# Kernel optimization log

Measured on AMD Instinct MI355X. Metric: run time of the kernel, lower is better.

Reference implementation:

```python
"""Two-layer hybrid streaming-encoder trunk.

Layer 0 (even): pre-RMSNorm, then one combined input projection whose columns
are split between a Conformer convolution module (GLU, causal depthwise
conv31, LayerNorm over channels, swish) and a chunked gated linear attention
(GLA) with a low-rank data-dependent gate. The two outputs are concatenated
and passed through one output projection.
Layer 1 (odd): pre-RMSNorm, then forgetting attention (FoX) with QK-norm and
per-head forget gates, swept in 128-query blocks.
Each layer ends with a pre-RMSNorm PEER product-key expert-retrieval FFN.

Inputs: x (BATCH, SEQ, D_MODEL) float32 plus per-layer parameters.
Output: (BATCH, SEQ, D_MODEL).
"""
import jax
import jax.numpy as jnp
from jax import lax
import numpy as np

D_MODEL = 1024
BATCH = 4
SEQ = 8192
DEPTH = 2

CHUNK = 64
EPS = 1e-6
CONV_CH = D_MODEL // 2
CONV_WIDTH = 31
GLA_HEADS = 4
GLA_DK = D_MODEL // 16
GLA_DV = D_MODEL // 8
GLA_GATE_RANK = 16
GLA_GATE_TAU = 16.0
FOX_HEADS = 16
FOX_HD = D_MODEL // FOX_HEADS
Q_BLOCK = 128
PEER_HEADS = 8
PEER_NKEYS = 128
PEER_N = PEER_NKEYS * PEER_NKEYS
PEER_QDIM = 256
PEER_TOPK = 16
PEER_TOKEN_BLOCK = 128

EVEN_IN = 2 * CONV_CH + 2 * GLA_HEADS * GLA_DK + 2 * GLA_HEADS * GLA_DV + GLA_GATE_RANK
ODD_IN = 3 * FOX_HEADS * FOX_HD + FOX_HEADS


def rms_norm(x, g):
    xf = x.astype(jnp.float32)
    y = xf * lax.rsqrt(jnp.mean(xf * xf, axis=-1, keepdims=True) + EPS)
    return (y * g.astype(jnp.float32)).astype(x.dtype)


def layer_norm(x, g, b):
    xf = x.astype(jnp.float32)
    mu = jnp.mean(xf, axis=-1, keepdims=True)
    xc = xf - mu
    y = xc * lax.rsqrt(jnp.mean(xc * xc, axis=-1, keepdims=True) + EPS)
    return (y * g.astype(jnp.float32) + b.astype(jnp.float32)).astype(x.dtype)


def conformer_conv(val, gate, conv_w, conv_b, ln_g, ln_b):
    u = val * jax.nn.sigmoid(gate)
    w = conv_w.astype(u.dtype)[:, None, :]
    y = lax.conv_general_dilated(u, w, window_strides=(1,), padding=[(CONV_WIDTH - 1, 0)],
                                 dimension_numbers=('NWC', 'WIO', 'NWC'),
                                 feature_group_count=u.shape[-1])
    y = y + conv_b.astype(y.dtype)
    return jax.nn.silu(layer_norm(y, ln_g, ln_b))


def gla_chunked(q, k, v, log_a):
    B, S, H, dk = q.shape
    dv = v.shape[-1]
    n = S // CHUNK

    def to_chunks(t):
        return t.reshape(B, n, CHUNK, H, t.shape[-1]).transpose(1, 0, 3, 2, 4)

    qc, kc, vc, gc = to_chunks(q * (dk ** -0.5)), to_chunks(k), to_chunks(v), to_chunks(log_a)
    causal = jnp.tril(jnp.ones((CHUNK, CHUNK), dtype=bool))

    def step(state, inp):
        qi, ki, vi, gi = inp
        b = jnp.cumsum(gi, axis=2)
        b_last = b[:, :, -1:, :]
        o_inter = jnp.einsum('bhtk,bhkv->bhtv', qi * jnp.exp(b), state)
        diff = b[:, :, :, None, :] - b[:, :, None, :, :]
        decay = jnp.exp(jnp.where(causal[:, :, None], diff, -jnp.inf))
        attn = jnp.einsum('bhtk,bhsk,bhtsk->bhts', qi, ki, decay)
        o = o_inter + jnp.einsum('bhts,bhsv->bhtv', attn, vi)
        k_dec = ki * jnp.exp(b_last - b)
        new_state = state * jnp.exp(b_last[:, :, 0, :, None]) + jnp.einsum('bhsk,bhsv->bhkv', k_dec, vi)
        return new_state, o

    s0 = jnp.zeros((B, H, dk, dv), jnp.float32)
    _, o = lax.scan(step, s0, (qc, kc, vc, gc))
    return o.transpose(1, 0, 3, 2, 4).reshape(B, S, H, dv)


def even_mix(h, w_in, conv_w, conv_b, ln_g, ln_b, gate_w2, gate_b, gla_norm_g, w_out):
    B, S, _ = h.shape
    hk = GLA_HEADS * GLA_DK
    hv = GLA_HEADS * GLA_DV
    p = h @ w_in
    cuts = [int(c) for c in np.cumsum([CONV_CH, CONV_CH, hk, hk, hv, hv])]
    a_val, a_gate, q, k, v, r, glr = jnp.split(p, cuts, axis=-1)
    y_a = conformer_conv(a_val, a_gate, conv_w, conv_b, ln_g, ln_b)
    f32 = jnp.float32
    log_a = jax.nn.log_sigmoid((glr @ gate_w2 + gate_b).astype(f32)) / GLA_GATE_TAU
    o = gla_chunked(q.reshape(B, S, GLA_HEADS, GLA_DK).astype(f32),
                    k.reshape(B, S, GLA_HEADS, GLA_DK).astype(f32),
                    v.reshape(B, S, GLA_HEADS, GLA_DV).astype(f32),
                    log_a.reshape(B, S, GLA_HEADS, GLA_DK))
    o = rms_norm(o, gla_norm_g).reshape(B, S, hv).astype(h.dtype)
    y_b = o * jax.nn.silu(r)
    return jnp.concatenate([y_a, y_b], axis=-1) @ w_out


def fox_mix(h, w_in, fgate_b, q_g, k_g, w_out):
    B, S, _ = h.shape
    hd = FOX_HEADS * FOX_HD
    p = h @ w_in
    q, k, v, fz = jnp.split(p, [hd, 2 * hd, 3 * hd], axis=-1)
    q = rms_norm(q.reshape(B, S, FOX_HEADS, FOX_HD), q_g).transpose(0, 2, 1, 3)
    k = rms_norm(k.reshape(B, S, FOX_HEADS, FOX_HD), k_g).transpose(0, 2, 1, 3)
    v = v.reshape(B, S, FOX_HEADS, FOX_HD).transpose(0, 2, 1, 3)
    f32 = jnp.float32
    log_f = jax.nn.log_sigmoid(fz.astype(f32) + fgate_b.astype(f32))
    c = jnp.cumsum(log_f, axis=1).transpose(0, 2, 1)
    scale = FOX_HD ** -0.5
    pos = jnp.arange(S)
    outs = []
    for i in range(S // Q_BLOCK):
        lo, hi = i * Q_BLOCK, (i + 1) * Q_BLOCK
        logits = jnp.einsum('bhqd,bhkd->bhqk', q[:, :, lo:hi], k[:, :, :hi]).astype(f32) * scale
        logits = logits + c[:, :, lo:hi, None] - c[:, :, None, :hi]
        mask = pos[lo:hi, None] >= pos[None, :hi]
        probs = jax.nn.softmax(jnp.where(mask, logits, -jnp.inf), axis=-1)
        outs.append(jnp.einsum('bhqk,bhkd->bhqd', probs.astype(v.dtype), v[:, :, :hi]))
    o = jnp.concatenate(outs, axis=2).transpose(0, 2, 1, 3).reshape(B, S, hd)
    return o @ w_out


def peer_ffn(h, wq, keys, u, v):
    B, S, D = h.shape
    f32 = jnp.float32
    half = PEER_QDIM // 2
    q = (h @ wq).reshape(B, S, PEER_HEADS, 2, half).astype(f32)
    s1 = jnp.einsum('bshd,hnd->bshn', q[..., 0, :], keys[:, 0].astype(f32))
    s2 = jnp.einsum('bshd,hnd->bshn', q[..., 1, :], keys[:, 1].astype(f32))
    v1, i1 = lax.top_k(s1, PEER_TOPK)
    v2, i2 = lax.top_k(s2, PEER_TOPK)
    cand = (v1[..., :, None] + v2[..., None, :]).reshape(B, S, PEER_HEADS, PEER_TOPK * PEER_TOPK)
    sc, j = lax.top_k(cand, PEER_TOPK)
    e1 = jnp.take_along_axis(i1, j // PEER_TOPK, axis=-1)
    e2 = jnp.take_along_axis(i2, j % PEER_TOPK, axis=-1)
    experts = e1 * PEER_NKEYS + e2
    gates = jax.nn.softmax(sc, axis=-1)
    nb = (B * S) // PEER_TOKEN_BLOCK
    ne = PEER_HEADS * PEER_TOPK
    hb = h.reshape(nb, PEER_TOKEN_BLOCK, D)
    eb = experts.reshape(nb, PEER_TOKEN_BLOCK, ne)
    gb = gates.reshape(nb, PEER_TOKEN_BLOCK, ne).astype(h.dtype)

    def block(args):
        ht, et, gt = args
        act = jax.nn.gelu(jnp.einsum('td,ted->te', ht, u[et]), approximate=False)
        return jnp.einsum('te,ted->td', gt * act, v[et])

    out = lax.map(block, (hb, eb, gb))
    return out.reshape(B, S, D)


def setup_inputs(seed: int = 0) -> dict:
    key = jax.random.key(seed)
    ks = iter(jax.random.split(key, 32))
    n_even = (DEPTH + 1) // 2
    n_odd = DEPTH // 2
    f32 = jnp.float32
    D = D_MODEL

    def nrm(shape, scale):
        return jax.random.normal(next(ks), shape, f32) * scale

    def gain(shape):
        return 1.0 + 0.05 * jax.random.normal(next(ks), shape, f32)

    return {
        'x': nrm((BATCH, SEQ, D), 1.0),
        'ev_norm_mix': gain((n_even, D)),
        'ev_w_in': nrm((n_even, D, EVEN_IN), D ** -0.5),
        'ev_conv_w': nrm((n_even, CONV_WIDTH, CONV_CH), CONV_WIDTH ** -0.5),
        'ev_conv_b': nrm((n_even, CONV_CH), 0.02),
        'ev_conv_ln_g': gain((n_even, CONV_CH)),
        'ev_conv_ln_b': nrm((n_even, CONV_CH), 0.02),
        'ev_gate_w2': nrm((n_even, GLA_GATE_RANK, GLA_HEADS * GLA_DK), GLA_GATE_RANK ** -0.5),
        'ev_gate_b': nrm((n_even, GLA_HEADS * GLA_DK), 0.1),
        'ev_gla_norm_g': gain((n_even, GLA_DV)),
        'ev_w_out': nrm((n_even, CONV_CH + GLA_HEADS * GLA_DV, D), (CONV_CH + GLA_HEADS * GLA_DV) ** -0.5),
        'od_norm_mix': gain((n_odd, D)),
        'od_w_in': nrm((n_odd, D, ODD_IN), D ** -0.5),
        'od_fgate_b': jax.random.uniform(next(ks), (n_odd, FOX_HEADS), f32, minval=1.0, maxval=4.0),
        'od_q_norm_g': gain((n_odd, FOX_HD)),
        'od_k_norm_g': gain((n_odd, FOX_HD)),
        'od_w_out': nrm((n_odd, FOX_HEADS * FOX_HD, D), (FOX_HEADS * FOX_HD) ** -0.5),
        'ffn_norm': gain((DEPTH, D)),
        'peer_wq': nrm((DEPTH, D, PEER_HEADS * PEER_QDIM), D ** -0.5),
        'peer_keys': nrm((DEPTH, PEER_HEADS, 2, PEER_NKEYS, PEER_QDIM // 2), (PEER_QDIM // 2) ** -0.5),
        'peer_u': nrm((DEPTH, PEER_N, D), D ** -0.5),
        'peer_v': nrm((DEPTH, PEER_N, D), (PEER_HEADS * PEER_TOPK) ** -0.5),
    }


def reference(x, ev_norm_mix, ev_w_in, ev_conv_w, ev_conv_b, ev_conv_ln_g, ev_conv_ln_b,
              ev_gate_w2, ev_gate_b, ev_gla_norm_g, ev_w_out,
              od_norm_mix, od_w_in, od_fgate_b, od_q_norm_g, od_k_norm_g, od_w_out,
              ffn_norm, peer_wq, peer_keys, peer_u, peer_v):
    for layer in range(DEPTH):
        j = layer // 2
        if layer % 2 == 0:
            h = rms_norm(x, ev_norm_mix[j])
            x = x + even_mix(h, ev_w_in[j], ev_conv_w[j], ev_conv_b[j], ev_conv_ln_g[j], ev_conv_ln_b[j],
                             ev_gate_w2[j], ev_gate_b[j], ev_gla_norm_g[j], ev_w_out[j])
        else:
            h = rms_norm(x, od_norm_mix[j])
            x = x + fox_mix(h, od_w_in[j], od_fgate_b[j], od_q_norm_g[j], od_k_norm_g[j], od_w_out[j])
        h = rms_norm(x, ffn_norm[layer])
        x = x + peer_ffn(h, peer_wq[layer], peer_keys[layer], peer_u[layer], peer_v[layer])
    return x
```

## Files before the change

### kernel.hip

```cpp
#include <hip/hip_runtime.h>
#include <hip/hip_cooperative_groups.h>
#include <hip/hip_bf16.h>
#include <cstdio>
#include <cstdint>
#include <cmath>
namespace cg = cooperative_groups;
namespace pg8 {
#define PG8_LAS __attribute__((address_space(3)))
typedef unsigned short bf16_t;
typedef short bf16x8 __attribute__((ext_vector_type(8)));
typedef float f32x4 __attribute__((ext_vector_type(4)));
typedef unsigned u32x4 __attribute__((ext_vector_type(4)));
constexpr int BM = 256, BK = 64, HALF = 128, HTB = HALF * BK * 2  , STAGE_BYTES = 8 * HTB, NXCD = 8, WGM = 8;

__host__ __device__ __forceinline__ int lds_byte(int r, int c) { const int st = (r >> 4) * 2 + (c >> 5), rr = r & 15, cc = c & 31, ob = rr * 64 + cc * 2; return st * 1024 + (ob ^ (((ob >> 9) & 1) << 5)); }
__host__ __device__ __forceinline__ void stage_rc(int b, int& R, int& C) { const int st = b / 1024, sb = b % 1024, swz = sb ^ (((sb >> 9) & 1) << 5); R = (st >> 1) * 16 + swz / 64; C = (st & 1) * 32 + (swz % 64) / 2; }
__host__ __device__ __forceinline__ int perm32(int rho) { const int n = rho >> 4, i = rho & 15; return 8 * (i >> 2) + 4 * n + (i & 3); }

struct Unit { int pm, pn; };
struct Gemm { const bf16_t* A; const bf16_t* Bt; int M, N, K; };

struct StaticOrder {
    int nM, nN, nwg, G, c;
    __host__ __device__ void init(int M, int N, int G_, int c_) { nM = M / BM; nN = N / BM; nwg = nM * nN; G = G_; c = c_; }
// ... 1210 lines not shown
        CE_D(val[12],val[13]);
        CE_D(val[14],val[15]);
        { auto r_=__builtin_amdgcn_permlane32_swap(__float_as_uint(val[15]),__float_as_uint(val[15]),false,false); const float p_=__uint_as_float(hi?r_[0]:r_[1]); top[0]=fmaxf(val[0],p_); }
        { auto r_=__builtin_amdgcn_permlane32_swap(__float_as_uint(val[14]),__float_as_uint(val[14]),false,false); const float p_=__uint_as_float(hi?r_[0]:r_[1]); top[1]=fmaxf(val[1],p_); }
        { auto r_=__builtin_amdgcn_permlane32_swap(__float_as_uint(val[13]),__float_as_uint(val[13]),false,false); const float p_=__uint_as_float(hi?r_[0]:r_[1]); top[2]=fmaxf(val[2],p_); }
        { auto r_=__builtin_amdgcn_permlane32_swap(__float_as_uint(val[12]),__float_as_uint(val[12]),false,false); const float p_=__uint_as_float(hi?r_[0]:r_[1]); top[3]=fmaxf(val[3],p_); }
        { auto r_=__builtin_amdgcn_permlane32_swap(__float_as_uint(val[11]),__float_as_uint(val[11]),false,false); const float p_=__uint_as_float(hi?r_[0]:r_[1]); top[4]=fmaxf(val[4],p_); }
        { auto r_=__builtin_amdgcn_permlane32_swap(__float_as_uint(val[10]),__float_as_uint(val[10]),false,false); const float p_=__uint_as_float(hi?r_[0]:r_[1]); top[5]=fmaxf(val[5],p_); }
        { auto r_=__builtin_amdgcn_permlane32_swap(__float_as_uint(val[9]),__float_as_uint(val[9]),false,false); const float p_=__uint_as_float(hi?r_[0]:r_[1]); top[6]=fmaxf(val[6],p_); }
        { auto r_=__builtin_amdgcn_permlane32_swap(__float_as_uint(val[8]),__float_as_uint(val[8]),false,false); const float p_=__uint_as_float(hi?r_[0]:r_[1]); top[7]=fmaxf(val[7],p_); }
        { auto r_=__builtin_amdgcn_permlane32_swap(__float_as_uint(val[7]),__float_as_uint(val[7]),false,false); const float p_=__uint_as_float(hi?r_[0]:r_[1]); top[8]=fmaxf(val[8],p_); }
        { auto r_=__builtin_amdgcn_permlane32_swap(__float_as_uint(val[6]),__float_as_uint(val[6]),false,false); const float p_=__uint_as_float(hi?r_[0]:r_[1]); top[9]=fmaxf(val[9],p_); }
        { auto r_=__builtin_amdgcn_permlane32_swap(__float_as_uint(val[5]),__float_as_uint(val[5]),false,false); const float p_=__uint_as_float(hi?r_[0]:r_[1]); top[10]=fmaxf(val[10],p_); }
        { auto r_=__builtin_amdgcn_permlane32_swap(__float_as_uint(val[4]),__float_as_uint(val[4]),false,false); const float p_=__uint_as_float(hi?r_[0]:r_[1]); top[11]=fmaxf(val[11],p_); }
        { auto r_=__builtin_amdgcn_permlane32_swap(__float_as_uint(val[3]),__float_as_uint(val[3]),false,false); const float p_=__uint_as_float(hi?r_[0]:r_[1]); top[12]=fmaxf(val[12],p_); }
        { auto r_=__builtin_amdgcn_permlane32_swap(__float_as_uint(val[2]),__float_as_uint(val[2]),false,false); const float p_=__uint_as_float(hi?r_[0]:r_[1]); top[13]=fmaxf(val[13],p_); }
        { auto r_=__builtin_amdgcn_permlane32_swap(__float_as_uint(val[1]),__float_as_uint(val[1]),false,false); const float p_=__uint_as_float(hi?r_[0]:r_[1]); top[14]=fmaxf(val[14],p_); }
        { auto r_=__builtin_amdgcn_permlane32_swap(__float_as_uint(val[0]),__float_as_uint(val[0]),false,false); const float p_=__uint_as_float(hi?r_[0]:r_[1]); top[15]=fmaxf(val[15],p_); }
        CE_D(top[0],top[8]);
        CE_D(top[1],top[9]);
        CE_D(top[2],top[10]);
        CE_D(top[3],top[11]);
        CE_D(top[4],top[12]);
        CE_D(top[5],top[13]);
        CE_D(top[6],top[14]);
        CE_D(top[7],top[15]);
        CE_D(top[0],top[4]);
        CE_D(top[1],top[5]);
        CE_D(top[2],top[6]);
        CE_D(top[3],top[7]);
        CE_D(top[8],top[12]);
        CE_D(top[9],top[13]);
        CE_D(top[10],top[14]);
        CE_D(top[11],top[15]);
        CE_D(top[0],top[2]);
        CE_D(top[1],top[3]);
        CE_D(top[4],top[6]);
        CE_D(top[5],top[7]);
        CE_D(top[8],top[10]);
        CE_D(top[9],top[11]);
        CE_D(top[12],top[14]);
        CE_D(top[13],top[15]);
        CE_D(top[0],top[1]);
        CE_D(top[2],top[3]);
        CE_D(top[4],top[5]);
        CE_D(top[6],top[7]);
        CE_D(top[8],top[9]);
        CE_D(top[10],top[11]);
        CE_D(top[12],top[13]);
        CE_D(top[14],top[15]);
    }
#undef CE_D
}
template <class Sched> __device__ __forceinline__ void peer_topk(const bfu* PQ, const bfu* KEYS, unsigned short* EXP, float* GATE, LAS unsigned char* lds, const Sched& S) {
    const int tid = tid_fresh(), lane = tid & 63, wave = tid >> 6, r32 = lane & 31, hi = lane >> 5;
    const LAS unsigned char* kl0 = lds + r32 * TK_PITCH + 16 * hi;
    pg8::Unit un;
    for (int ui = 0; S.next(ui, un); ++ui) { const int h = un.pn;
        __syncthreads();
        { const bfu* src = KEYS + (size_t)h * 32768;
#pragma unroll
          for (int q = 0; q < 8; ++q) { const int c = tid + q * 512, row = c >> 4, piece = c & 15; *(LAS v4u*)(lds + row * TK_PITCH + piece * 16) = *(const v4u*)(src + (size_t)c * 8); } }
        __syncthreads();
    { const int tile = un.pm * 8 + wave; const int tok = tile * 32 + r32;

        float v1[16], v2[16];
        top16_of_scores(PQ + (size_t)tok * 2048 + h * 256 + 8 * hi, kl0, hi, v1);
        top16_of_scores(PQ + (size_t)tok * 2048 + h * 256 + 128 + 8 * hi, kl0 + 128 * TK_PITCH, hi, v2);
        float cand[25]; unsigned pay[25];
#define CAND(c, a0, b0, a1, b1) do { const float s_ = hi ? (v1[a1] + v2[b1]) : (v1[a0] + v2[b0]); const unsigned code_ = hi ? (unsigned)((a1) * 16 + (b1)) : (unsigned)((a0) * 16 + (b0)); \
        cand[c] = __uint_as_float((__float_as_uint(s_) & ~255u) | code_); \
        pay[c] = hi ? (((__float_as_uint(v1[a1]) & 127u) << 7) | (__float_as_uint(v2[b1]) & 127u)) : (((__float_as_uint(v1[a0]) & 127u) << 7) | (__float_as_uint(v2[b0]) & 127u)); } while (0)
    CAND(0, 0, 0, 0, 1);
    CAND(1, 0, 2, 0, 3);
    CAND(2, 0, 4, 0, 5);
    CAND(3, 0, 6, 0, 7);
    CAND(4, 0, 8, 0, 9);
    CAND(5, 0, 10, 0, 11);
    CAND(6, 0, 12, 0, 13);
    CAND(7, 0, 14, 0, 15);
    CAND(8, 1, 0, 1, 1);
    CAND(9, 1, 2, 1, 3);
    CAND(10, 1, 4, 1, 5);
    CAND(11, 1, 6, 1, 7);
    CAND(12, 2, 0, 2, 1);
    CAND(13, 2, 2, 2, 3);
    CAND(14, 2, 4, 3, 0);
    CAND(15, 3, 1, 3, 2);
    CAND(16, 3, 3, 4, 0);
    CAND(17, 4, 1, 4, 2);
    CAND(18, 5, 0, 5, 1);
    CAND(19, 6, 0, 6, 1);
    CAND(20, 7, 0, 7, 1);
    CAND(21, 8, 0, 9, 0);
    CAND(22, 10, 0, 11, 0);
    CAND(23, 12, 0, 13, 0);
    CAND(24, 14, 0, 15, 0);
#undef CAND
        float sc[16]; unsigned ex[16];
#pragma unroll
        for (int i = 0; i < 16; ++i) { float m = cand[0];
#pragma unroll
            for (int j = 1; j < 25; ++j) m = fmaxf(m, cand[j]);
            m = pair_max(m); unsigned pl = 0u;
#pragma unroll
            for (int j = 0; j < 25; ++j) { const bool eq = (cand[j] == m); pl = eq ? pay[j] : pl; cand[j] = eq ? -INFINITY : cand[j]; }
            { auto rr = __builtin_amdgcn_permlane32_swap(pl, pl, false, false); pl = rr[0] | rr[1]; }
            sc[i] = m; ex[i] = pl; }
        float z = 0.f; const float scmax = sc[0];
#pragma unroll
        for (int i = 0; i < 16; ++i) { sc[i] = __expf(sc[i] - scmax); z += sc[i]; }
        const float rz = 1.0f / z;
        if (hi == 0) { v4u o0, o1; o0.x = ex[0] | (ex[1] << 16); o0.y = ex[2] | (ex[3] << 16); o0.z = ex[4] | (ex[5] << 16); o0.w = ex[6] | (ex[7] << 16);
            o1.x = ex[8] | (ex[9] << 16); o1.y = ex[10] | (ex[11] << 16); o1.z = ex[12] | (ex[13] << 16); o1.w = ex[14] | (ex[15] << 16);
            v4u* d = (v4u*)(EXP + (size_t)tok * 128 + h * 16); d[0] = o0; d[1] = o1; }
        else { f32x4* d = (f32x4*)(GATE + (size_t)tok * 128 + h * 16);
#pragma unroll
            for (int q = 0; q < 4; ++q) d[q] = (f32x4){sc[4 * q] * rz, sc[4 * q + 1] * rz, sc[4 * q + 2] * rz, sc[4 * q + 3] * rz}; } } }
}
#ifndef DBG_CUMSUM_REP
#define DBG_CUMSUM_REP 1
#endif
#ifndef DBG_GATHER_REP
#define DBG_GATHER_REP 1
#endif
__device__ __forceinline__ float gelu_erf(float x) { return 0.5f * x * (1.0f + erff(x * 0.70710678118654752f)); }
__device__ __forceinline__ float row16_sum(float v) {
    v += __builtin_bit_cast(float, __builtin_amdgcn_update_dpp(0, __builtin_bit_cast(int, v), 0x128, 0xf, 0xf, false));
    v += __builtin_bit_cast(float, __builtin_amdgcn_update_dpp(0, __builtin_bit_cast(int, v), 0x124, 0xf, 0xf, false));
    v += __builtin_bit_cast(float, __builtin_amdgcn_update_dpp(0, __builtin_bit_cast(int, v), 0x122, 0xf, 0xf, false));
    v += __builtin_bit_cast(float, __builtin_amdgcn_update_dpp(0, __builtin_bit_cast(int, v), 0x121, 0xf, 0xf, false));
    return v;
}
__device__ __forceinline__ float ub0(unsigned w) { return (float)(w & 0xffu); }
__device__ __forceinline__ float ub1(unsigned w) { return (float)((w >> 8) & 0xffu); }
__device__ __forceinline__ float ub2(unsigned w) { return (float)((w >> 16) & 0xffu); }
__device__ __forceinline__ float ub3(unsigned w) { return (float)(w >> 24); }
__device__ __forceinline__ float gelu_poly(float v) {
    const float av = fabsf(v), t = __builtin_amdgcn_rcpf(av * 0.2316418882f + 1.0f);
    float q = t * 0.5307027145f + (-0.7265760135f); q = q * t + 0.7107068705f; q = q * t + (-0.142248368f); q = q * t + 0.127414796f; q = q * t;
    const float m = v * (q * __builtin_amdgcn_exp2f(v * v * (-0.72134752044f)));
    return v < 0.f ? m : v - m;
}
__device__ __forceinline__ void peer_hq(const float* XF, const float* SSP, const float* gain, unsigned* HQ, float* SH, int G) {
    const int tid = tid_fresh(), lane = tid & 63, wave = tid >> 6; const int gw = bid_fresh() * NWV + wave, NGW = G * NWV;
    const f32x4 g0 = *(const f32x4*)(gain + 16 * lane), g1 = *(const f32x4*)(gain + 16 * lane + 4), g2 = *(const f32x4*)(gain + 16 * lane + 8), g3 = *(const f32x4*)(gain + 16 * lane + 12);
    for (int tok = gw; tok < M; tok += NGW) {
        const float rstd = row_rstd16(SSP, tok); const float* xr = XF + (size_t)tok * D + 16 * lane;
        const f32x4 a[4] = {*(const f32x4*)xr * rstd * g0, *(const f32x4*)(xr + 4) * rstd * g1, *(const f32x4*)(xr + 8) * rstd * g2, *(const f32x4*)(xr + 12) * rstd * g3};
        float mx = 0.f;
#pragma unroll
        for (int q = 0; q < 4; ++q) mx = fmaxf(mx, fmaxf(fmaxf(fabsf(a[q][0]), fabsf(a[q][1])), fmaxf(fabsf(a[q][2]), fabsf(a[q][3]))));
#pragma unroll
        for (int o = 1; o < 64; o <<= 1) mx = fmaxf(mx, __shfl_xor(mx, o));
        const float sh = (mx > 0.f) ? mx * (1.0f / 127.0f) : 1.0f, inv = 1.0f / sh;
        v4u oh, ol;
#pragma unroll
        for (int k = 0; k < 4; ++k) { unsigned wh = 0, wl = 0;
#pragma unroll
            for (int b = 0; b < 4; ++b) { const float t = a[k][b] * inv; const float qh = __builtin_rintf(t); const int ql = (int)__builtin_rintf((t - qh) * 128.0f);
                wh |= ((unsigned)(int)qh & 0xffu) << (8 * b); wl |= ((unsigned)ql & 0xffu) << (8 * b); }
            oh[k] = wh; ol[k] = wl; }
        unsigned* dst = HQ + (size_t)tok * 512 + (lane & 15) * 16 + (lane >> 4) * 4;
        *(v4u*)dst = oh;
        if (lane == 0) SH[tok] = sh;
    }
}
struct URow { v4u hh[4]; float sh, ga, gb; int ea, eb; };
__device__ __forceinline__ void urow_prefetch(URow& n, const unsigned* HQ, const float* SH, const unsigned short* EXP, const float* GATE, int tok, int j, int lane) {
    const unsigned* hq = HQ + (size_t)tok * 512 + j * 16;
#pragma unroll
    for (int q = 0; q < 4; ++q) n.hh[q] = *(const v4u*)(hq + 4 * q);
    n.sh = SH[tok]; n.ea = EXP[(size_t)tok * 128 + lane]; n.eb = EXP[(size_t)tok * 128 + 64 + lane]; n.ga = GATE[(size_t)tok * 128 + lane]; n.gb = GATE[(size_t)tok * 128 + 64 + lane];
}
__device__ __forceinline__ float urow_dot(const v4u (&w)[4], const v4u (&hh)[4]) {
    int dh = 0;
#pragma unroll
    for (int c = 0; c < 4; ++c)
#pragma unroll
        for (int k = 0; k < 4; ++k) dh = __builtin_amdgcn_sdot4((int)w[c][k], (int)hh[c][k], dh, false);
    return row16_sum((float)dh);
}
__device__ __forceinline__ void peer_u_rows(const unsigned* HQ, const float* SH, const unsigned char* U8, const float* USC, const float* VSC, const unsigned short* EXP, const float* GATE_WGT, float* WOUT,
                                            LAS unsigned char* lds, int G, int x, int sub) {
    const int tid = tid_fresh(), lane = tid & 63, wave = tid >> 6, j = lane & 15, g16 = lane >> 4;
    const int w8 = sub * NWV + wave, NW8 = (G >> 3) * NWV;
    LAS int* lst = (LAS int*)(lds + wave * 2048); LAS float* dbuf = (LAS float*)(lds + wave * 2048 + 512);
    const unsigned uoff0 = 16u * (unsigned)j;
    LAS float* usl = (LAS float*)(lds + 16384); LAS float* vsl = usl + 2048;
    { const int i4 = tid * 4; *(LAS f32x4*)(usl + i4) = *(const f32x4*)(USC + x * 2048 + i4); *(LAS f32x4*)(vsl + i4) = *(const f32x4*)(VSC + x * 2048 + i4); }
    __syncthreads();
    URow cur; if (w8 < M) urow_prefetch(cur, HQ, SH, EXP, GATE_WGT, w8, j, lane);
    for (int tok = w8; tok < M; tok += NW8) {
        v4u hh[4];
#pragma unroll
        for (int q = 0; q < 4; ++q) hh[q] = cur.hh[q];
        const float sh = cur.sh, ga = cur.ga, gb = cur.gb; const int ea = cur.ea, eb = cur.eb;
        const bool ina = (ea >> 11) == x, inb = (eb >> 11) == x;
        const unsigned long long ma = __ballot(ina), mb = __ballot(inb);
        const int na = __popcll(ma), n = na + __popcll(mb);
        const int pa = __builtin_amdgcn_mbcnt_hi((unsigned)(ma >> 32), __builtin_amdgcn_mbcnt_lo((unsigned)ma, 0u)), pb = na + __builtin_amdgcn_mbcnt_hi((unsigned)(mb >> 32), __builtin_amdgcn_mbcnt_lo((unsigned)mb, 0u));
        if (ina) lst[pa] = (ea << 8) | lane;
        if (inb) lst[pb] = (eb << 8) | (64 + lane);
        float usa = 0.f, vsa = 0.f, usb = 0.f, vsb = 0.f;
        if (ina) { usa = usl[ea & 2047]; vsa = vsl[ea & 2047]; }
        if (inb) { usb = usl[eb & 2047]; vsb = vsl[eb & 2047]; }
        LDS_WAIT();
        v4u w[6][4]; int ent[6];
#pragma unroll
        for (int it = 0; it < 6; ++it) { ent[it] = -1;
            if (4 * it < n) { const int idx = 4 * it + g16; if (idx < n) { ent[it] = lst[idx]; const unsigned char* rp = U8 + (uoff0 + (unsigned)(ent[it] >> 8) * 1024u);
#pragma unroll
                for (int c = 0; c < 4; ++c) w[it][c] = *(const v4u*)(rp + 256 * c); } } }
        if (tok + NW8 < M) urow_prefetch(cur, HQ, SH, EXP, GATE_WGT, tok + NW8, j, lane);
#pragma unroll
        for (int it = 0; it < 6; ++it) if (4 * it < n) { const float d = urow_dot(w[it], hh); if (j == 0 && ent[it] >= 0) dbuf[ent[it] & 255] = d; }
        for (int it = 6; 4 * it < n; ++it) { const int idx = 4 * it + g16; int e1 = -1; v4u w1[4] = {};
            if (idx < n) { e1 = lst[idx]; const unsigned char* rp = U8 + (uoff0 + (unsigned)(e1 >> 8) * 1024u);
#pragma unroll
                for (int c = 0; c < 4; ++c) w1[c] = *(const v4u*)(rp + 256 * c); }
            const float d = urow_dot(w1, hh); if (j == 0 && e1 >= 0) dbuf[e1 & 255] = d; }
        LDS_WAIT();
        if (ina) WOUT[(size_t)tok * 128 + lane] = ga * gelu_poly(dbuf[lane] * (sh * usa)) * vsa;
        if (inb) WOUT[(size_t)tok * 128 + 64 + lane] = gb * gelu_poly(dbuf[64 + lane] * (sh * usb)) * vsb;
        LDS_WAIT();
    }
}
__device__ __forceinline__ float sum_groups8(float v) {
    v += __builtin_bit_cast(float, __builtin_amdgcn_update_dpp(0, __builtin_bit_cast(int, v), 0x128, 0xf, 0xf, false));
    { auto r = __builtin_amdgcn_permlane16_swap(__float_as_uint(v), __float_as_uint(v), false, false); v = __uint_as_float(r[0]) + __uint_as_float(r[1]); }
    { auto r = __builtin_amdgcn_permlane32_swap(__float_as_uint(v), __float_as_uint(v), false, false); v = __uint_as_float(r[0]) + __uint_as_float(r[1]); }
    return v;
}
struct VPre { float wa, wb; int ea, eb; };
__device__ __forceinline__ void v_prefetch(VPre& n, const float* WGT, const unsigned short* EXP, int tok, int lane) {
    n.wa = WGT[(size_t)tok * 128 + lane]; n.wb = WGT[(size_t)tok * 128 + 64 + lane]; n.ea = EXP[(size_t)tok * 128 + lane]; n.eb = EXP[(size_t)tok * 128 + 64 + lane];
}
__device__ __forceinline__ void peer_v_slice(const float* XF, float* XO, const float* WGT, const unsigned char* V8T, const unsigned short* EXP,
                                             bfu* XB, float* SSP, LAS unsigned char* lds, int G, int x, int sub) {
    const int tid = tid_fresh(), lane = tid & 63, wave = tid >> 6, j8 = lane & 7, g8 = lane >> 3;
    const int w8 = sub * NWV + wave, NW8 = (G >> 3) * NWV;
    const unsigned voff0 = (unsigned)x * (16384u * 128u) + 16u * (unsigned)j8;
    const int wqa = (lane >> 5) * 32 + (lane & 7) * 4 + ((lane >> 3) & 3);
    const int coff = 128 * x + 16 * j8 + ((lane >> 5) & 1) * 8 + ((lane >> 4) & 1) * 4;
    VPre cur[2];
#pragma unroll
    for (int h = 0; h < 2; ++h) if (w8 + h * NW8 < M) v_prefetch(cur[h], WGT, EXP, w8 + h * NW8, lane);
    for (int tok0 = w8; tok0 < M; tok0 += 2 * NW8) {
        float sw[2]; v4u rows[2][16]; int wq[2][4]; f32x4 xin[2]; bool live[2];
#pragma unroll
        for (int h = 0; h < 2; ++h) { live[h] = (tok0 + h * NW8 < M);
            LAS int* ebuf = (LAS int*)(lds + wave * 2048 + h * 1024); LAS char* wq8 = (LAS char*)(lds + wave * 2048 + h * 1024 + 512);
            float wmax = fmaxf(fabsf(cur[h].wa), fabsf(cur[h].wb));
#pragma unroll
            for (int o = 1; o < 64; o <<= 1) wmax = fmaxf(wmax, __shfl_xor(wmax, o));
            sw[h] = (wmax > 0.f) ? wmax * (1.0f / 127.0f) : 1.0f; const float inv = 1.0f / sw[h];
            ebuf[lane] = cur[h].ea; ebuf[64 + lane] = cur[h].eb;
            wq8[wqa] = (char)(int)__builtin_rintf(cur[h].wa * inv); wq8[64 + wqa] = (char)(int)__builtin_rintf(cur[h].wb * inv); }
        LDS_WAIT();
#pragma unroll
        for (int h = 0; h < 2; ++h) if (live[h]) { const int tok = tok0 + h * NW8;
            LAS int* ebuf = (LAS int*)(lds + wave * 2048 + h * 1024); LAS char* wq8 = (LAS char*)(lds + wave * 2048 + h * 1024 + 512);
#pragma unroll
            for (int it = 0; it < 16; ++it) rows[h][it] = *(const v4u*)(V8T + (voff0 + (unsigned)ebuf[8 * it + g8] * 128u));
#pragma unroll
            for (int q = 0; q < 4; ++q) wq[h][q] = *(const LAS int*)(wq8 + q * 32 + g8 * 4);
            xin[h] = *(const f32x4*)(XF + (size_t)tok * D + coff); }
#pragma unroll
        for (int h = 0; h < 2; ++h) if (tok0 + (2 + h) * NW8 < M) v_prefetch(cur[h], WGT, EXP, tok0 + (2 + h) * NW8, lane);
#pragma unroll
        for (int h = 0; h < 2; ++h) if (live[h]) { const int tok = tok0 + h * NW8;
            int acc[16];
#pragma unroll
            for (int i = 0; i < 16; ++i) acc[i] = 0;
#pragma unroll
            for (int q = 0; q < 4; ++q)
#pragma unroll
                for (int k = 0; k < 4; ++k) { const unsigned A = rows[h][4 * q][k], B = rows[h][4 * q + 1][k], C = rows[h][4 * q + 2][k], Dd = rows[h][4 * q + 3][k];
                    const unsigned p0 = __builtin_amdgcn_perm(A, B, 0x01050004u), p1 = __builtin_amdgcn_perm(A, B, 0x03070206u), q0 = __builtin_amdgcn_perm(C, Dd, 0x01050004u), q1 = __builtin_amdgcn_perm(C, Dd, 0x03070206u);
                    const unsigned t0 = __builtin_amdgcn_perm(p0, q0, 0x01000504u), t1 = __builtin_amdgcn_perm(p0, q0, 0x03020706u), t2 = __builtin_amdgcn_perm(p1, q1, 0x01000504u), t3 = __builtin_amdgcn_perm(p1, q1, 0x03020706u);
                    acc[4 * k] = __builtin_amdgcn_sdot4((int)t0, wq[h][q], acc[4 * k], false); acc[4 * k + 1] = __builtin_amdgcn_sdot4((int)t1, wq[h][q], acc[4 * k + 1], false);
                    acc[4 * k + 2] = __builtin_amdgcn_sdot4((int)t2, wq[h][q], acc[4 * k + 2], false); acc[4 * k + 3] = __builtin_amdgcn_sdot4((int)t3, wq[h][q], acc[4 * k + 3], false); }
            int r8[8];
#pragma unroll
            for (int i = 0; i < 8; ++i) { auto r = __builtin_amdgcn_permlane32_swap((unsigned)acc[i], (unsigned)acc[i + 8], false, false); r8[i] = (int)r[0] + (int)r[1]; }
            f32x4 c4;
#pragma unroll
            for (int i = 0; i < 4; ++i) { auto r = __builtin_amdgcn_permlane16_swap((unsigned)r8[i], (unsigned)r8[i + 4], false, false); const int v = (int)r[0] + (int)r[1];
                c4[i] = (float)(v + __builtin_amdgcn_update_dpp(0, v, 0x128, 0xf, 0xf, false)) * sw[h]; }
            float ss = 0.f;
            if ((lane & 8) == 0) { const f32x4 o = xin[h] + c4;
                ss = (o[0] * o[0] + o[1] * o[1]) + (o[2] * o[2] + o[3] * o[3]);
                *(f32x4*)(XO + (size_t)tok * D + coff) = o;
                v2u b; b.x = pk2(o[0], o[1]); b.y = pk2(o[2], o[3]); *(v2u*)(XB + (size_t)tok * D + coff) = b; }
            ss = wave_sum(ss);
            if (lane == 0) { SSP[(size_t)tok * 16 + 2 * x] = ss; SSP[(size_t)tok * 16 + 2 * x + 1] = 0.f; } }
        LDS_WAIT();
    }
}
__device__ __forceinline__ void fox_prep(bfu* QKV, const float* qg, const float* kg, const float* LFT, float* CB, int G) {
    const int tid = tid_fresh(), lane = tid & 63, wave = tid >> 6; const int gw = bid_fresh() * NWV + wave, NGW = G * NWV;
    for (int crep = 0; crep < DBG_CUMSUM_REP; ++crep)
    if (wave == 0 && (bid_fresh() & 3) == 0 && (bid_fresh() >> 2) < 64 && G >= 256) {
        const int bh = bid_fresh() >> 2, b = bh >> 4, h = bh & 15; const float* src = LFT + (size_t)b * SEQ * 16 + h; float* dst = CB + (size_t)bh * SEQ; float carry = 0.f;
#pragma unroll 4
        for (int r = 0; r < 32; ++r) { const float* sp = src + (size_t)(256 * r + 4 * lane) * 16; const float p0 = logsigf_(sp[0]), p1 = p0 + logsigf_(sp[16]), p2 = p1 + logsigf_(sp[32]), p3 = p2 + logsigf_(sp[48]);
            float inc = p3;
#pragma unroll
            for (int o = 1; o < 64; o <<= 1) { const float t = __shfl_up(inc, o); if (lane >= o) inc += t; }
            const float base = carry + (inc - p3); const float k = -1.4426950408889634f;
            *(f32x4*)(dst + 256 * r + 4 * lane) = (f32x4){k * (base + p0), k * (base + p1), k * (base + p2), k * (base + p3)};
            carry += __shfl(inc, 63); }
    } else if (G < 256 && gw < 64) {
        const int bh = gw, b = bh >> 4, h = bh & 15; const float* src = LFT + (size_t)b * SEQ * 16 + h; float* dst = CB + (size_t)bh * SEQ; float carry = 0.f;
        for (int r = 0; r < 32; ++r) { const float* sp = src + (size_t)(256 * r + 4 * lane) * 16; const float p0 = logsigf_(sp[0]), p1 = p0 + logsigf_(sp[16]), p2 = p1 + logsigf_(sp[32]), p3 = p2 + logsigf_(sp[48]);
            float inc = p3;
#pragma unroll
            for (int o = 1; o < 64; o <<= 1) { const float t = __shfl_up(inc, o); if (lane >= o) inc += t; }
            const float base = carry + (inc - p3); const float k = -1.4426950408889634f;
            *(f32x4*)(dst + 256 * r + 4 * lane) = (f32x4){k * (base + p0), k * (base + p1), k * (base + p2), k * (base + p3)};
            carry += __shfl(inc, 63); }
    }
    const float C2 = 0.125f * 1.4426950408889634f;
    int wi = gw, nwk = NGW;
    if (G == 256) { if ((gw & 31) == 0) return; wi = gw - ((gw >> 5) + 1); nwk = NGW - 64; }
    for (int it = wi; it < 2 * M; it += nwk) { const int row = it >> 1, which = it & 1; bfu* p = QKV + (size_t)which * ((size_t)M * D) + (size_t)row * D + 8 * lane; const float* gn = which ? kg : qg; const float sc = which ? 1.0f : C2;
        const f32x4 g0 = *(const f32x4*)(gn + 8 * (lane & 7)), g1 = *(const f32x4*)(gn + 8 * (lane & 7) + 4);
#pragma unroll
        for (int q = 0; q < 2; ++q) { const v4u w = *(const v4u*)(p + 512 * q);
            float v[8] = {bflo(w.x), bfhi(w.x), bflo(w.y), bfhi(w.y), bflo(w.z), bfhi(w.z), bflo(w.w), bfhi(w.w)};
            float s = 0.f;
#pragma unroll
            for (int i = 0; i < 8; ++i) s += v[i] * v[i];
            s += __shfl_xor(s, 1); s += __shfl_xor(s, 2); s += __shfl_xor(s, 4);
            const float rs = sc * __builtin_amdgcn_rsqf(s * (1.f / 64.f) + EPSF);
            v4u o; o.x = pk2(v[0] * rs * g0[0], v[1] * rs * g0[1]); o.y = pk2(v[2] * rs * g0[2], v[3] * rs * g0[3]); o.z = pk2(v[4] * rs * g1[0], v[5] * rs * g1[1]); o.w = pk2(v[6] * rs * g1[2], v[7] * rs * g1[3]);
            *(v4u*)(p + 512 * q) = o; } }
}
#define RLX_AGENT __ATOMIC_RELAXED, __HIP_MEMORY_SCOPE_AGENT
#define XB_TMO      128
#define XB_XCNT(j)  (256  + 64 * (j))
#define XB_XSUB(j)  (1280 + 64 * (j))
#define XB_XGEN(j)  (2304 + 64 * (j))
#define XB_TOP      3328
#define XB_TOPGEN   3392
#define XCD_BAR_WORDS 3456
#define XB_SPIN_CAP (1u << 18)

__device__ __forceinline__ unsigned xb_ld(unsigned* p)              { return __hip_atomic_load(p, __ATOMIC_RELAXED, __HIP_MEMORY_SCOPE_AGENT); }
// ... 36 lines not shown
        if (nloc == 0u) { xcd_barrier_complete(bar, b.x, nloc, nx); b.st[0] = nloc; b.st[1] = nx; }
        const unsigned old = xb_add(&bar[XB_XSUB(b.x)], 1u);
        const unsigned gen = old / nloc;
        if (old + 1u == (gen + 1u) * nloc) {
            __builtin_amdgcn_fence(__ATOMIC_RELEASE, "agent");
            asm volatile("s_waitcnt vmcnt(0)" ::: "memory");
            const unsigned og = xb_add(&bar[XB_TOP], 1u);
            const unsigned tg = og / nx;
            if (og + 1u == (tg + 1u) * nx) xb_add(&bar[XB_TOPGEN], 1u);
            else XB_SPIN(xb_ld(&bar[XB_TOPGEN]) == tg, bar);
            __builtin_amdgcn_fence(__ATOMIC_ACQUIRE, "agent");
            xb_add(&bar[XB_XGEN(b.x)], 1u);
            asm volatile("s_waitcnt vmcnt(0)" ::: "memory");
        } else {
            XB_SPIN(xb_ld(&bar[XB_XGEN(b.x)]) == gen, bar);
            __builtin_amdgcn_fence(__ATOMIC_ACQUIRE, "agent");
            asm volatile("s_waitcnt vmcnt(0)" ::: "memory");
        }
    }
    __syncthreads();
}

struct Params { const float* in[22]; float* out; unsigned char* ws; int ph_lo, ph_hi; };
constexpr int N_PHASES = 16;
#ifndef DBG_PROBE_U
#define DBG_PROBE_U 0
#endif
#ifndef DBG_PROBE_V
#define DBG_PROBE_V 0
#endif
#ifndef DBG_PROBE_ATT
#define DBG_PROBE_ATT 0
#endif
#ifndef DBG_DUP
#define DBG_DUP 0
#endif
#ifndef SKIPMASK
#define SKIPMASK 0
#endif
#define PH_ON(n) (!((SKIPMASK >> (n)) & 1))
typedef const __attribute__((address_space(4))) Params* KP;
__device__ __forceinline__ KP kparams() { KP k = (KP)__builtin_amdgcn_kernarg_segment_ptr(); asm volatile("" : "+s"(k)); return k; }
#define WSP(T, off) ((T*)(ws + (off)))
__global__ void __launch_bounds__(NTH, 2) trunk_fwd(Params p_unused) {
    extern __shared__ __attribute__((aligned(16))) unsigned char lds_raw[];
    LAS unsigned char* lds = (LAS unsigned char*)lds_raw;
    cg::grid_group grid = cg::this_grid();
    volatile LAS unsigned* xst = (volatile LAS unsigned*)(lds + LDS_BYTES - 64);
    if (threadIdx.x < 2) xst[threadIdx.x] = 0u;
    __syncthreads();
    XcdBarrier xbar = xcd_barrier_post((unsigned*)(kparams()->ws + WS_BAR), xst);
    int ph_hi; { KP k0 = kparams(); ph_hi = k0->ph_hi; }
    for (int ph = kparams()->ph_lo; ph < ph_hi; ++ph) {
        if (ph == 7 || ph == 14) continue;
        for (int rep = 0; rep < (((DBG_DUP >> ph) & 1) ? 2 : 1); ++rep) {
        if (rep) xcd_barrier(xbar);
        KP kp = kparams(); unsigned char* ws = kp->ws; int G = gridDim.x; asm volatile("" : "+s"(G));
        switch (ph) {
        case 0: if (PH_ON(0)) { const float* inl[22];
#pragma unroll
                  for (int i = 0; i < 22; ++i) inl[i] = kp->in[i];
                  p0_prologue(inl, ws, lds, G); } break;
        case 1: if (PH_ON(1)) { pg8::Gemm g{WSP(bfu, WS_XB), WSP(const bfu, WS_WINE), M, EVEN_PAD, D}; pg8::StaticOrder S; S.init(M, EVEN_PAD, G, (int)bid_fresh());
                  pg8::EpiScale<1> E{WSP(bfu, WS_R1), EVEN_IN, EVEN_IN, WSP(float, WS_SS)}; pg8::gemm_phase<pg8::EpiScale<1>, pg8::StaticOrder, true, true>(lds, g, S, E); } break;
        case 2: if (PH_ON(2)) { for (int u = bid_fresh(); u < M / 32; u += G) conv_unit(WSP(bfu, WS_R1), kp->in[3], kp->in[4], kp->in[5], kp->in[6], WSP(bfu, WS_R2), lds, u);
                  for (int u = bid_fresh(); u < 2048; u += G) gla_g1_unit(WSP(bfu, WS_R1), kp->in[7], kp->in[8], kp->out, WSP(float, WS_DEC), lds, u); } break;
        case 3: if (PH_ON(3)) gla_g2(kp->out, WSP(float, WS_DEC), G); break;
        case 4: if (PH_ON(4)) { for (int u = bid_fresh(); u < 2048; u += G) gla_g3_unit(WSP(bfu, WS_R1), kp->in[7], kp->in[8], kp->in[9], kp->out, WSP(bfu, WS_R2), lds, u); } break;
        case 5: case 12: if (PH_ON(5)) { const bool odd = (ph == 12); pg8::Gemm g{odd ? WSP(bfu, WS_R1) : WSP(bfu, WS_R2), (const bfu*)(ws + (odd ? WS_WOUTO : WS_WOUTE)), M, D, D}; pg8::StaticOrder S; S.init(M, D, G, (int)bid_fresh());
                  pg8::EpiResid E{odd ? (const float*)kp->out : kp->in[0], kp->out, WSP(bfu, WS_XB), WSP(float, WS_SSP)}; pg8::gemm_phase<pg8::EpiResid, pg8::StaticOrder, true, true>(lds, g, S, E); } break;
        case 6: case 13: if (PH_ON(6)) { const int l = (ph == 13); pg8::Gemm g{WSP(bfu, WS_XB), (const bfu*)(ws + WS_WQ + (size_t)l * 4 * MiB), M, 2048, D}; pg8::StaticOrder S; S.init(M, 2048, G, (int)bid_fresh());
                  pg8::EpiScale<16> E{WSP(bfu, WS_R1), 2048, 2048, WSP(float, WS_SSP)}; pg8::gemm_phase<pg8::EpiScale<16>, pg8::StaticOrder, true, true>(lds, g, S, E);
                  peer_hq(kp->out, WSP(float, WS_SSP), kp->in[17] + l * 1024, WSP(unsigned, WS_R2), WSP(float, WS_SS), G);
                  __syncthreads();
                  peer_topk(WSP(bfu, WS_R1), WSP(const bfu, WS_KEYS) + (size_t)l * 262144, WSP(unsigned short, WS_EXP), WSP(float, WS_GATE), lds, S); } break;
        case 7: case 14: break;
        case 8: case 15: if (PH_ON(8)) { const int l = (ph == 15); const unsigned char* U8 = ws + WS_UV + (size_t)l * 2 * 16777216; const float* USC = WSP(const float, WS_USC) + l * 2 * 16384;
#if DBG_PROBE_U
                  peer_u_rows(WSP(unsigned, WS_R2), WSP(float, WS_SS), U8, USC, USC + 16384, WSP(unsigned short, WS_EXP), WSP(float, WS_GATE), WSP(float, WS_R1), lds, G, bid_fresh() & 7, bid_fresh() >> 3);
                  xcd_barrier(xbar);
#endif
                  peer_u_rows(WSP(unsigned, WS_R2), WSP(float, WS_SS), U8, USC, USC + 16384, WSP(unsigned short, WS_EXP), WSP(float, WS_GATE), WSP(float, WS_GATE), lds, G, bid_fresh() & 7, bid_fresh() >> 3);
                  xcd_barrier(xbar);
#if DBG_PROBE_V
                  peer_v_slice(kparams()->out, WSP(float, WS_R1), WSP(float, WS_GATE), ws + WS_UV + (size_t)l * 2 * 16777216 + 16777216, WSP(unsigned short, WS_EXP), WSP(bfu, WS_R1 + 128 * MiB), WSP(float, WS_LFT), lds, G, bid_fresh() & 7, bid_fresh() >> 3);
                  xcd_barrier(xbar);
#endif
                  peer_v_slice(kparams()->out, kparams()->out, WSP(float, WS_GATE), ws + WS_UV + (size_t)l * 2 * 16777216 + 16777216, WSP(unsigned short, WS_EXP), WSP(bfu, WS_XB), WSP(float, WS_SSP), lds, G, bid_fresh() & 7, bid_fresh() >> 3); } break;
        case 9: if (PH_ON(9)) { pg8::Gemm g{WSP(bfu, WS_XB), WSP(const bfu, WS_WINO), M, ODD_PAD, D}; pg8::StaticOrder S; S.init(M, ODD_PAD, G, (int)bid_fresh());
                  pg8::EpiQkv E{WSP(bfu, WS_R1), WSP(float, WS_SSP), WSP(float, WS_LFT), kp->in[13]}; pg8::gemm_phase<pg8::EpiQkv, pg8::StaticOrder, true, true>(lds, g, S, E); } break;
        case 10: if (PH_ON(10)) fox_prep(WSP(bfu, WS_R1), kp->in[14], kp->in[15], WSP(float, WS_LFT), WSP(float, WS_CB), G); break;
        case 11: if (PH_ON(11)) { bfu* R1 = WSP(bfu, WS_R1); const attn_body::AttnTensors AT{(const attn_body::bf16*)R1, (const attn_body::bf16*)(R1 + (size_t)M * D), (const attn_body::bf16*)(R1 + (size_t)2 * M * D), (attn_body::bf16*)R1};
#if DBG_PROBE_ATT
                  { const attn_body::AttnTensors AT2{(const attn_body::bf16*)R1, (const attn_body::bf16*)(R1 + (size_t)M * D), (const attn_body::bf16*)(R1 + (size_t)2 * M * D), (attn_body::bf16*)WSP(bfu, WS_R2)};
                    attn_body::attn_phase_dyn<8>((char*)lds_raw, AT2, WSP(float, WS_CB), kp->in[14], kp->in[15], (unsigned*)(ws + WS_BAR + 15360 + 32)); xcd_barrier(xbar); }
#endif
                  attn_body::attn_phase_dyn<14>((char*)lds_raw, AT, WSP(float, WS_CB), kp->in[14], kp->in[15], (unsigned*)(ws + WS_BAR + 15360)); } break;
        default: break;
        }
        }
        if (ph + 1 < ph_hi) { if (ph == kparams()->ph_lo) grid.sync(); else xcd_barrier(xbar); }
    }
}

extern "C" void kernel_launch(void* const* d_in, const int* in_sizes, int n_in, void* d_out, int out_size, void* d_ws, size_t ws_size, hipStream_t stream) {
    static int grid = 0;
    if (grid == 0) {
        if (n_in != 22 || out_size != M * D || ws_size < WS_END) { fprintf(stderr, "kernel_launch: unexpected problem (n_in %d, out %d, ws %zu)\n", n_in, out_size, ws_size); grid = -1; return; }
        int dev = 0, cus = 0, per_cu = 0;
        (void)hipGetDevice(&dev); (void)hipDeviceGetAttribute(&cus, hipDeviceAttributeMultiprocessorCount, dev);
        if (hipFuncSetAttribute((const void*)trunk_fwd, hipFuncAttributeMaxDynamicSharedMemorySize, LDS_BYTES) != hipSuccess) { fprintf(stderr, "kernel_launch: hipFuncSetAttribute failed\n"); grid = -1; return; }
        if (hipOccupancyMaxActiveBlocksPerMultiprocessor(&per_cu, (const void*)trunk_fwd, NTH, LDS_BYTES) != hipSuccess || per_cu < 1) { fprintf(stderr, "kernel_launch: occupancy query says %d\n", per_cu); per_cu = 1; }
        (void)hipGetLastError();
        grid = (cus / 8) * 8;
        fprintf(stderr, "kernel_launch: grid %d (cus %d, per_cu %d)\n", grid, cus, per_cu);
    }
    if (grid < 0) return;
    Params p{};
    for (int i = 0; i < 22; ++i) p.in[i] = (const float*)d_in[i];
    p.out = (float*)d_out; p.ws = (unsigned char*)d_ws; p.ph_lo = 0; p.ph_hi = N_PHASES;
    (void)hipMemsetAsync((char*)d_ws + WS_BAR, 0, 16384, stream);
    void* args[] = {&p};
    hipError_t e = hipLaunchCooperativeKernel((const void*)trunk_fwd, dim3(grid), dim3(NTH), args, LDS_BYTES, stream);
    if (e != hipSuccess) fprintf(stderr, "cooperative launch failed: %s (grid %d)\n", hipGetErrorString(e), grid);
}
```

Measured before the change: 3.198 ms.

## Split PEER top-k into its own phase with per-head block assignment

Moves the PEER query quantization and top-k retrieval out of the query-GEMM phase into a separate phase, synchronized by a barrier. Top-k now assigns each block one head (bid&7) and loads that head's key table into LDS once, then strides over token tiles, instead of reloading keys for every GEMM tile unit. It also changes the HQ quantized-query layout so lanes write contiguously, and skips the bf16 copy and sum-of-squares writes in the final layer's value pass, since nothing reads them. The extra phase adds one grid-wide barrier per layer.

```diff
diff --git a/kernel.hip b/kernel.hip
--- a/kernel.hip
+++ b/kernel.hip
@@ -1286,18 +1286,14 @@
     }
 #undef CE_D
 }
-template <class Sched> __device__ __forceinline__ void peer_topk(const bfu* PQ, const bfu* KEYS, unsigned short* EXP, float* GATE, LAS unsigned char* lds, const Sched& S) {
-    const int tid = tid_fresh(), lane = tid & 63, wave = tid >> 6, r32 = lane & 31, hi = lane >> 5;
+__device__ __forceinline__ void peer_topk(const bfu* PQ, const bfu* KEYS, unsigned short* EXP, float* GATE, LAS unsigned char* lds, int G) {
+    const int tid = tid_fresh(), lane = tid & 63, wave = tid >> 6, r32 = lane & 31, hi = lane >> 5; const int bid = bid_fresh(), h = bid & 7, g = bid >> 3, NG = G >> 3;
+    { const bfu* src = KEYS + (size_t)h * 32768;
+#pragma unroll
+      for (int q = 0; q < 8; ++q) { const int c = tid + q * 512, row = c >> 4, piece = c & 15; *(LAS v4u*)(lds + row * TK_PITCH + piece * 16) = *(const v4u*)(src + (size_t)c * 8); } }
+    __syncthreads();
     const LAS unsigned char* kl0 = lds + r32 * TK_PITCH + 16 * hi;
-    pg8::Unit un;
-    for (int ui = 0; S.next(ui, un); ++ui) { const int h = un.pn;
-        __syncthreads();
-        { const bfu* src = KEYS + (size_t)h * 32768;
-#pragma unroll
-          for (int q = 0; q < 8; ++q) { const int c = tid + q * 512, row = c >> 4, piece = c & 15; *(LAS v4u*)(lds + row * TK_PITCH + piece * 16) = *(const v4u*)(src + (size_t)c * 8); } }
-        __syncthreads();
-    { const int tile = un.pm * 8 + wave; const int tok = tile * 32 + r32;
-
+    for (int tile = g + NG * wave; tile < M / 32; tile += NG * NWV) { const int tok = tile * 32 + r32;
         float v1[16], v2[16];
         top16_of_scores(PQ + (size_t)tok * 2048 + h * 256 + 8 * hi, kl0, hi, v1);
         top16_of_scores(PQ + (size_t)tok * 2048 + h * 256 + 128 + 8 * hi, kl0 + 128 * TK_PITCH, hi, v2);
@@ -1350,7 +1346,7 @@
             v4u* d = (v4u*)(EXP + (size_t)tok * 128 + h * 16); d[0] = o0; d[1] = o1; }
         else { f32x4* d = (f32x4*)(GATE + (size_t)tok * 128 + h * 16);
 #pragma unroll
-            for (int q = 0; q < 4; ++q) d[q] = (f32x4){sc[4 * q] * rz, sc[4 * q + 1] * rz, sc[4 * q + 2] * rz, sc[4 * q + 3] * rz}; } } }
+            for (int q = 0; q < 4; ++q) d[q] = (f32x4){sc[4 * q] * rz, sc[4 * q + 1] * rz, sc[4 * q + 2] * rz, sc[4 * q + 3] * rz}; } }
 }
 #ifndef DBG_CUMSUM_REP
 #define DBG_CUMSUM_REP 1
@@ -1395,16 +1391,16 @@
             for (int b = 0; b < 4; ++b) { const float t = a[k][b] * inv; const float qh = __builtin_rintf(t); const int ql = (int)__builtin_rintf((t - qh) * 128.0f);
                 wh |= ((unsigned)(int)qh & 0xffu) << (8 * b); wl |= ((unsigned)ql & 0xffu) << (8 * b); }
             oh[k] = wh; ol[k] = wl; }
-        unsigned* dst = HQ + (size_t)tok * 512 + (lane & 15) * 16 + (lane >> 4) * 4;
+        unsigned* dst = HQ + (size_t)tok * 512 + lane * 4;
         *(v4u*)dst = oh;
         if (lane == 0) SH[tok] = sh;
     }
 }
 struct URow { v4u hh[4]; float sh, ga, gb; int ea, eb; };
 __device__ __forceinline__ void urow_prefetch(URow& n, const unsigned* HQ, const float* SH, const unsigned short* EXP, const float* GATE, int tok, int j, int lane) {
-    const unsigned* hq = HQ + (size_t)tok * 512 + j * 16;
-#pragma unroll
-    for (int q = 0; q < 4; ++q) n.hh[q] = *(const v4u*)(hq + 4 * q);
+    const unsigned* hq = HQ + (size_t)tok * 512 + j * 4;
+#pragma unroll
+    for (int q = 0; q < 4; ++q) n.hh[q] = *(const v4u*)(hq + 64 * q);
     n.sh = SH[tok]; n.ea = EXP[(size_t)tok * 128 + lane]; n.eb = EXP[(size_t)tok * 128 + 64 + lane]; n.ga = GATE[(size_t)tok * 128 + lane]; n.gb = GATE[(size_t)tok * 128 + 64 + lane];
 }
 __device__ __forceinline__ float urow_dot(const v4u (&w)[4], const v4u (&hh)[4]) {
@@ -1471,7 +1467,7 @@
     n.wa = WGT[(size_t)tok * 128 + lane]; n.wb = WGT[(size_t)tok * 128 + 64 + lane]; n.ea = EXP[(size_t)tok * 128 + lane]; n.eb = EXP[(size_t)tok * 128 + 64 + lane];
 }
 __device__ __forceinline__ void peer_v_slice(const float* XF, float* XO, const float* WGT, const unsigned char* V8T, const unsigned short* EXP,
-                                             bfu* XB, float* SSP, LAS unsigned char* lds, int G, int x, int sub) {
+                                             bfu* XB, float* SSP, LAS unsigned char* lds, int G, int x, int sub, bool last) {
     const int tid = tid_fresh(), lane = tid & 63, wave = tid >> 6, j8 = lane & 7, g8 = lane >> 3;
     const int w8 = sub * NWV + wave, NW8 = (G >> 3) * NWV;
     const unsigned voff0 = (unsigned)x * (16384u * 128u) + 16u * (unsigned)j8;
@@ -1526,9 +1522,9 @@
             if ((lane & 8) == 0) { const f32x4 o = xin[h] + c4;
                 ss = (o[0] * o[0] + o[1] * o[1]) + (o[2] * o[2] + o[3] * o[3]);
                 *(f32x4*)(XO + (size_t)tok * D + coff) = o;
-                v2u b; b.x = pk2(o[0], o[1]); b.y = pk2(o[2], o[3]); *(v2u*)(XB + (size_t)tok * D + coff) = b; }
-            ss = wave_sum(ss);
-            if (lane == 0) { SSP[(size_t)tok * 16 + 2 * x] = ss; SSP[(size_t)tok * 16 + 2 * x + 1] = 0.f; } }
+                if (!last) { v2u b; b.x = pk2(o[0], o[1]); b.y = pk2(o[2], o[3]); *(v2u*)(XB + (size_t)tok * D + coff) = b; } }
+            if (!last) { ss = wave_sum(ss);
+                if (lane == 0) { SSP[(size_t)tok * 16 + 2 * x] = ss; SSP[(size_t)tok * 16 + 2 * x + 1] = 0.f; } } }
         LDS_WAIT();
     }
 }
@@ -1671,7 +1667,6 @@
     XcdBarrier xbar = xcd_barrier_post((unsigned*)(kparams()->ws + WS_BAR), xst);
     int ph_hi; { KP k0 = kparams(); ph_hi = k0->ph_hi; }
     for (int ph = kparams()->ph_lo; ph < ph_hi; ++ph) {
-        if (ph == 7 || ph == 14) continue;
         for (int rep = 0; rep < (((DBG_DUP >> ph) & 1) ? 2 : 1); ++rep) {
         if (rep) xcd_barrier(xbar);
         KP kp = kparams(); unsigned char* ws = kp->ws; int G = gridDim.x; asm volatile("" : "+s"(G));
@@ -1689,11 +1684,10 @@
         case 5: case 12: if (PH_ON(5)) { const bool odd = (ph == 12); pg8::Gemm g{odd ? WSP(bfu, WS_R1) : WSP(bfu, WS_R2), (const bfu*)(ws + (odd ? WS_WOUTO : WS_WOUTE)), M, D, D}; pg8::StaticOrder S; S.init(M, D, G, (int)bid_fresh());
                   pg8::EpiResid E{odd ? (const float*)kp->out : kp->in[0], kp->out, WSP(bfu, WS_XB), WSP(float, WS_SSP)}; pg8::gemm_phase<pg8::EpiResid, pg8::StaticOrder, true, true>(lds, g, S, E); } break;
         case 6: case 13: if (PH_ON(6)) { const int l = (ph == 13); pg8::Gemm g{WSP(bfu, WS_XB), (const bfu*)(ws + WS_WQ + (size_t)l * 4 * MiB), M, 2048, D}; pg8::StaticOrder S; S.init(M, 2048, G, (int)bid_fresh());
-                  pg8::EpiScale<16> E{WSP(bfu, WS_R1), 2048, 2048, WSP(float, WS_SSP)}; pg8::gemm_phase<pg8::EpiScale<16>, pg8::StaticOrder, true, true>(lds, g, S, E);
+                  pg8::EpiScale<16> E{WSP(bfu, WS_R1), 2048, 2048, WSP(float, WS_SSP)}; pg8::gemm_phase<pg8::EpiScale<16>, pg8::StaticOrder, true, true>(lds, g, S, E); } break;
+        case 7: case 14: if (PH_ON(7)) { const int l = (ph == 14);
                   peer_hq(kp->out, WSP(float, WS_SSP), kp->in[17] + l * 1024, WSP(unsigned, WS_R2), WSP(float, WS_SS), G);
-                  __syncthreads();
-                  peer_topk(WSP(bfu, WS_R1), WSP(const bfu, WS_KEYS) + (size_t)l * 262144, WSP(unsigned short, WS_EXP), WSP(float, WS_GATE), lds, S); } break;
-        case 7: case 14: break;
+                  peer_topk(WSP(bfu, WS_R1), WSP(const bfu, WS_KEYS) + (size_t)l * 262144, WSP(unsigned short, WS_EXP), WSP(float, WS_GATE), lds, G); } break;
         case 8: case 15: if (PH_ON(8)) { const int l = (ph == 15); const unsigned char* U8 = ws + WS_UV + (size_t)l * 2 * 16777216; const float* USC = WSP(const float, WS_USC) + l * 2 * 16384;
 #if DBG_PROBE_U
                   peer_u_rows(WSP(unsigned, WS_R2), WSP(float, WS_SS), U8, USC, USC + 16384, WSP(unsigned short, WS_EXP), WSP(float, WS_GATE), WSP(float, WS_R1), lds, G, bid_fresh() & 7, bid_fresh() >> 3);
@@ -1702,10 +1696,10 @@
                   peer_u_rows(WSP(unsigned, WS_R2), WSP(float, WS_SS), U8, USC, USC + 16384, WSP(unsigned short, WS_EXP), WSP(float, WS_GATE), WSP(float, WS_GATE), lds, G, bid_fresh() & 7, bid_fresh() >> 3);
                   xcd_barrier(xbar);
 #if DBG_PROBE_V
-                  peer_v_slice(kparams()->out, WSP(float, WS_R1), WSP(float, WS_GATE), ws + WS_UV + (size_t)l * 2 * 16777216 + 16777216, WSP(unsigned short, WS_EXP), WSP(bfu, WS_R1 + 128 * MiB), WSP(float, WS_LFT), lds, G, bid_fresh() & 7, bid_fresh() >> 3);
+                  peer_v_slice(kparams()->out, WSP(float, WS_R1), WSP(float, WS_GATE), ws + WS_UV + (size_t)l * 2 * 16777216 + 16777216, WSP(unsigned short, WS_EXP), WSP(bfu, WS_R1 + 128 * MiB), WSP(float, WS_LFT), lds, G, bid_fresh() & 7, bid_fresh() >> 3, false);
                   xcd_barrier(xbar);
 #endif
-                  peer_v_slice(kparams()->out, kparams()->out, WSP(float, WS_GATE), ws + WS_UV + (size_t)l * 2 * 16777216 + 16777216, WSP(unsigned short, WS_EXP), WSP(bfu, WS_XB), WSP(float, WS_SSP), lds, G, bid_fresh() & 7, bid_fresh() >> 3); } break;
+                  peer_v_slice(kparams()->out, kparams()->out, WSP(float, WS_GATE), ws + WS_UV + (size_t)l * 2 * 16777216 + 16777216, WSP(unsigned short, WS_EXP), WSP(bfu, WS_XB), WSP(float, WS_SSP), lds, G, bid_fresh() & 7, bid_fresh() >> 3, l == 1); } break;
         case 9: if (PH_ON(9)) { pg8::Gemm g{WSP(bfu, WS_XB), WSP(const bfu, WS_WINO), M, ODD_PAD, D}; pg8::StaticOrder S; S.init(M, ODD_PAD, G, (int)bid_fresh());
                   pg8::EpiQkv E{WSP(bfu, WS_R1), WSP(float, WS_SSP), WSP(float, WS_LFT), kp->in[13]}; pg8::gemm_phase<pg8::EpiQkv, pg8::StaticOrder, true, true>(lds, g, S, E); } break;
         case 10: if (PH_ON(10)) fox_prep(WSP(bfu, WS_R1), kp->in[14], kp->in[15], WSP(float, WS_LFT), WSP(float, WS_CB), G); break;
```

Measured after the change: 3.185 ms. About the same (-0.4%).
